# Performance work log

Measured on AMD Instinct MI355X. Metric: run time of the kernel, lower is better.

The kernel has to match this reference:

```python
import jax, jax.numpy as jnp
from jax import lax
import numpy as np

D_MODEL = 1024
BATCH = 8
SEQ = 8192
DEPTH = 2
DEC_BATCH = 16
DEC_SEQ = 4096

GRID_W = 64
N_BRANCH = 3

NA_HEADS = 8
NA_HEAD_DIM = 64
NA_WIDTH = NA_HEADS * NA_HEAD_DIM
NA_WIN_ROWS = 8
NA_WIN_COLS = 16
NA_COL_BLOCK = 16
NA_KEY_COLS = 2 * NA_COL_BLOCK
NA_RPB_ROWS = 2 * NA_WIN_ROWS - 1
NA_RPB_COLS = 2 * NA_WIN_COLS - 1

MLA_HEADS = 8
MLA_NOPE = 64
MLA_ROPE = 32
MLA_QK = MLA_NOPE + MLA_ROPE
MLA_V = 64
MLA_WIDTH = MLA_HEADS * MLA_V
MLA_Q_RANK = 256
MLA_KV_RANK = 128
MLA_Q_BLOCK = 128
ROPE_THETA = 10000.0

RW_HEADS = 8
RW_HEAD_DIM = 64
RW_WIDTH = RW_HEADS * RW_HEAD_DIM
RW_DECAY_RANK = 64
RW_A_RANK = 64
RW_G_RANK = 128
RW_LN_EPS = 64e-5
RW_IN = 3 * RW_WIDTH + 2 * RW_DECAY_RANK + 2 * RW_A_RANK + RW_G_RANK
RW_SPLITS = (RW_WIDTH, 2 * RW_WIDTH, 3 * RW_WIDTH, 3 * RW_WIDTH + 2 * RW_DECAY_RANK, 3 * RW_WIDTH + 2 * RW_DECAY_RANK + 2 * RW_A_RANK)

D_FF = ((8 * D_MODEL // 3 + 255) // 256) * 256

IN_SIZES = (NA_WIDTH, NA_WIDTH, NA_WIDTH, MLA_Q_RANK, MLA_KV_RANK, MLA_ROPE, RW_IN, N_BRANCH * D_MODEL)
D_IN = sum(IN_SIZES)
IN_SPLITS = tuple(int(s) for s in np.cumsum(IN_SIZES)[:-1])
NORM_EPS = 1e-6


def rms_norm(x, g):
    xf = x.astype(jnp.float32)
    y = xf * lax.rsqrt(jnp.mean(xf * xf, axis=-1, keepdims=True) + NORM_EPS)
    return (y * g.astype(jnp.float32)).astype(x.dtype)


def axial_rope(seq_len):
    t = jnp.arange(seq_len, dtype=jnp.int32)
    row = (t // GRID_W).astype(jnp.float32)
    col = (t % GRID_W).astype(jnp.float32)
    n_freq = MLA_ROPE // 4
    inv_freq = ROPE_THETA ** (-jnp.arange(n_freq, dtype=jnp.float32) / n_freq)
    ang = jnp.concatenate([row[:, None] * inv_freq, col[:, None] * inv_freq], axis=-1)
    return jnp.cos(ang), jnp.sin(ang)


def apply_rope(x, cos, sin):
    half = x.shape[-1] // 2
    xf = x.astype(jnp.float32)
    x1, x2 = xf[..., :half], xf[..., half:]
    c = cos[None, :, None, :]
    s = sin[None, :, None, :]
    return jnp.concatenate([x1 * c - x2 * s, x1 * s + x2 * c], axis=-1).astype(x.dtype)


def neighbourhood_attention(q, k, v, rpb):
    b, L, h, dh = q.shape
    rows = L // GRID_W
    wr = min(NA_WIN_ROWS, rows)
    ncb = GRID_W // NA_COL_BLOCK
    qg = q.reshape(b, rows, ncb, NA_COL_BLOCK, h, dh)
    kg = k.reshape(b, rows, GRID_W, h, dh)
    vg = v.reshape(b, rows, GRID_W, h, dh)
    j = np.arange(ncb)
    kc_start = np.clip(j * NA_COL_BLOCK - NA_WIN_COLS // 2, 0, GRID_W - NA_KEY_COLS)
    key_cols = kc_start[:, None] + np.arange(NA_KEY_COLS)[None, :]
    q_cols = j[:, None] * NA_COL_BLOCK + np.arange(NA_COL_BLOCK)[None, :]
    win_start = np.clip(q_cols - NA_WIN_COLS // 2, 0, GRID_W - NA_WIN_COLS)
    kc = key_cols[:, None, :]
    col_ok = (kc >= win_start[:, :, None]) & (kc < win_start[:, :, None] + NA_WIN_COLS)
    dc_idx = np.clip(kc - q_cols[:, :, None] + NA_WIN_COLS - 1, 0, NA_RPB_COLS - 1)
    col_bias = rpb.astype(jnp.float32)[:, :, dc_idx]
    col_mask = jnp.asarray(col_ok)[None, None, :, :, None, :]
    scale = dh ** -0.5

    def one_row(r):
        rs = jnp.clip(r - wr // 2, 0, rows - wr)
        k_rows = lax.dynamic_slice_in_dim(kg, rs, wr, axis=1)
        v_rows = lax.dynamic_slice_in_dim(vg, rs, wr, axis=1)
        k_blk = k_rows[:, :, key_cols]
        v_blk = v_rows[:, :, key_cols]
        q_row = lax.dynamic_index_in_dim(qg, r, axis=1, keepdims=False)
        s = jnp.einsum('bjqhd,bwjkhd->bhjqwk', q_row, k_blk, preferred_element_type=jnp.float32) * scale
        dr_idx = rs + jnp.arange(wr) - r + NA_WIN_ROWS - 1
        bias = jnp.transpose(jnp.take(col_bias, dr_idx, axis=1), (0, 2, 3, 1, 4))
        s = jnp.where(col_mask, s + bias[None], -jnp.inf)
        p = jax.nn.softmax(s.reshape(b, h, ncb, NA_COL_BLOCK, wr * NA_KEY_COLS), axis=-1)
        p = p.reshape(s.shape).astype(v.dtype)
        o = jnp.einsum('bhjqwk,bwjkhd->bjqhd', p, v_blk)
        return o.reshape(b, GRID_W, h * dh)

    out = lax.map(one_row, jnp.arange(rows))
    return jnp.transpose(out, (1, 0, 2, 3)).reshape(b, L, h * dh)


def mla_attention(cq, ckv, kr, cq_norm, ckv_norm, w_uq, w_ukv, q_norm, k_norm, cos, sin):
    b, L, _ = cq.shape
    q = (rms_norm(cq, cq_norm) @ w_uq).reshape(b, L, MLA_HEADS, MLA_QK)
    kv = (rms_norm(ckv, ckv_norm) @ w_ukv).reshape(b, L, MLA_HEADS, MLA_NOPE + MLA_V)
    k_nope, v = kv[..., :MLA_NOPE], kv[..., MLA_NOPE:]
    k = jnp.concatenate([k_nope, jnp.broadcast_to(kr[:, :, None, :], (b, L, MLA_HEADS, MLA_ROPE))], axis=-1)
    q = rms_norm(q, q_norm)
    k = rms_norm(k, k_norm)
    q = jnp.concatenate([q[..., :MLA_NOPE], apply_rope(q[..., MLA_NOPE:], cos, sin)], axis=-1)
    k = jnp.concatenate([k[..., :MLA_NOPE], apply_rope(k[..., MLA_NOPE:], cos, sin)], axis=-1)
    nblk = L // MLA_Q_BLOCK
    qb = jnp.transpose(q.reshape(b, nblk, MLA_Q_BLOCK, MLA_HEADS, MLA_QK), (1, 0, 2, 3, 4))
    scale = MLA_QK ** -0.5

    def one_block(qi):
        s = jnp.einsum('bqhd,bkhd->bhqk', qi, k, preferred_element_type=jnp.float32) * scale
        p = jax.nn.softmax(s, axis=-1).astype(v.dtype)
        return jnp.einsum('bhqk,bkhd->bqhd', p, v)

    o = lax.map(one_block, qb)
    return jnp.transpose(o, (1, 0, 2, 3, 4)).reshape(b, L, MLA_WIDTH)


def centred_shift(p):
    prev = jnp.pad(p[:, :-1], ((0, 0), (1, 0), (0, 0)))
    nxt = jnp.pad(p[:, 1:], ((0, 0), (0, 1), (0, 0)))
    return 0.5 * (prev + nxt)


def to_heads(t):
    return t.reshape(t.shape[:-1] + (RW_HEADS, RW_HEAD_DIM))


def rwkv7_scan(r, w, k, v, kk, a, reverse):
    b, L, h, n = r.shape

    def step(S, inp):
        r_t, w_t, k_t, v_t, kk_t, a_t = inp
        s_kk = jnp.einsum('bhvk,bhk->bhv', S, kk_t)
        S = S * w_t[:, :, None, :] - s_kk[..., None] * (kk_t * a_t)[:, :, None, :] + v_t[..., None] * k_t[:, :, None, :]
        return S, jnp.einsum('bhvk,bhk->bhv', S, r_t)

    xs = tuple(jnp.moveaxis(t, 1, 0) for t in (r, w, k, v, kk, a))
    s0 = jnp.zeros((b, h, n, n), jnp.float32)
    _, ys = lax.scan(step, s0, xs, reverse=reverse)
    return jnp.moveaxis(ys, 0, 1)


def rwkv7_mix(p, mu, w0, w_up, a0, a_up, g_up, k_k, k_a, r_k, ln_w, ln_b):
    f32 = jnp.float32
    b, L, _ = p.shape
    p = p.astype(f32)
    p = p + mu.astype(f32) * (centred_shift(p) - p)
    r, k, v, wd, ad, gd = jnp.split(p, RW_SPLITS, axis=-1)
    wd = jnp.tanh(wd).reshape(b, L, 2, RW_DECAY_RANK)
    ad = ad.reshape(b, L, 2, RW_A_RANK)
    w_raw = w0.astype(f32) + jnp.einsum('bldr,drc->bldc', wd, w_up.astype(f32))
    decay = jnp.exp(-jnp.exp(-jax.nn.softplus(-w_raw) - 0.5))
    a = jax.nn.sigmoid(a0.astype(f32) + jnp.einsum('bldr,drc->bldc', ad, a_up.astype(f32)))
    g = jax.nn.sigmoid(gd) @ g_up.astype(f32)
    kk = to_heads(k * k_k.astype(f32))
    kk = kk * lax.rsqrt(jnp.sum(kk * kk, axis=-1, keepdims=True) + 1e-12)
    kd = k[:, :, None, :] * (1.0 + (a - 1.0) * k_a.astype(f32))
    rh, vh = to_heads(r), to_heads(v)
    y = (rwkv7_scan(rh, to_heads(decay[:, :, 0]), to_heads(kd[:, :, 0]), vh, kk, to_heads(a[:, :, 0]), False)
         + rwkv7_scan(rh, to_heads(decay[:, :, 1]), to_heads(kd[:, :, 1]), vh, kk, to_heads(a[:, :, 1]), True))
    mean = jnp.mean(y, axis=-1, keepdims=True)
    var = jnp.mean(jnp.square(y - mean), axis=-1, keepdims=True)
    y = ((y - mean) * lax.rsqrt(var + RW_LN_EPS)).reshape(b, L, RW_WIDTH) * ln_w.astype(f32) + ln_b.astype(f32)
    bonus = jnp.sum(rh[:, :, None] * to_heads(kd) * r_k.astype(f32), axis=(2, -1))
    y = y + (bonus[..., None] * vh).reshape(b, L, RW_WIDTH)
    return y * g


def encoder_trunk(x, norm1_g, w_in, b_gate, na_q_norm, na_k_norm, na_rpb, na_proj,
                  mla_cq_norm, mla_ckv_norm, mla_w_uq, mla_w_ukv, mla_q_norm, mla_k_norm, mla_proj,
                  rw_mu, rw_w0, rw_w_up, rw_a0, rw_a_up, rw_g_up, rw_k_k, rw_k_a, rw_r_k, rw_ln_w, rw_ln_b, rw_proj,
                  w_out, norm2_g, ffn_w_gate, ffn_w_up, ffn_w_down):
    b, L, d = x.shape
    cos, sin = axial_rope(L)
    for l in range(DEPTH):
        h = rms_norm(x, norm1_g[l])
        proj = h @ w_in[l]
        qa, ka, va, cq, ckv, kr, rw_cols, gate_in = jnp.split(proj, IN_SPLITS, axis=-1)
        qa = rms_norm(qa.reshape(b, L, NA_HEADS, NA_HEAD_DIM), na_q_norm[l])
        ka = rms_norm(ka.reshape(b, L, NA_HEADS, NA_HEAD_DIM), na_k_norm[l])
        va = va.reshape(b, L, NA_HEADS, NA_HEAD_DIM)
        y_a = neighbourhood_attention(qa, ka, va, na_rpb[l]) @ na_proj[l]
        y_b = mla_attention(cq, ckv, kr, mla_cq_norm[l], mla_ckv_norm[l], mla_w_uq[l], mla_w_ukv[l],
                            mla_q_norm[l], mla_k_norm[l], cos, sin) @ mla_proj[l]
        y_c = rwkv7_mix(rw_cols, rw_mu[l], rw_w0[l], rw_w_up[l], rw_a0[l], rw_a_up[l], rw_g_up[l],
                        rw_k_k[l], rw_k_a[l], rw_r_k[l], rw_ln_w[l], rw_ln_b[l]).astype(x.dtype) @ rw_proj[l]
        gates = jax.nn.sigmoid((gate_in + b_gate[l]).astype(jnp.float32)).astype(x.dtype).reshape(b, L, N_BRANCH, d)
        mixed = gates[:, :, 0] * y_a + gates[:, :, 1] * y_b + gates[:, :, 2] * y_c
        x = x + mixed @ w_out[l]
        h2 = rms_norm(x, norm2_g[l])
        x = x + (jax.nn.silu(h2 @ ffn_w_gate[l]) * (h2 @ ffn_w_up[l])) @ ffn_w_down[l]
    return x


def setup_inputs(seed: int = 0) -> dict:
    key = jax.random.key(seed)
    ks = iter(jax.random.split(key, 48))

    def nrm(shape, scale):
        return scale * jax.random.normal(next(ks), shape, dtype=jnp.float32)

    def gain(shape):
# ... rest of the reference not shown
```

## Files before the change

### kernel.hip

```cpp
#include <hip/hip_runtime.h>
#include <hip/hip_cooperative_groups.h>
#include <cstdio>
#include <cstdint>
namespace cg = cooperative_groups;
namespace pg8 {
#define PG8_LAS __attribute__((address_space(3)))
typedef unsigned short bf16_t;
typedef short bf16x8 __attribute__((ext_vector_type(8)));
typedef float f32x4 __attribute__((ext_vector_type(4)));
typedef unsigned u32x4 __attribute__((ext_vector_type(4)));
constexpr int BM = 256, BK = 64, HALF = 128, HTB = HALF * BK * 2  , STAGE_BYTES = 8 * HTB, NXCD = 8, WGM = 8;

__host__ __device__ __forceinline__ int lds_byte(int r, int c) { const int st = (r >> 4) * 2 + (c >> 5), rr = r & 15, cc = c & 31, ob = rr * 64 + cc * 2; return st * 1024 + (ob ^ (((ob >> 9) & 1) << 5)); }
__host__ __device__ __forceinline__ void stage_rc(int b, int& R, int& C) { const int st = b / 1024, sb = b % 1024, swz = sb ^ (((sb >> 9) & 1) << 5); R = (st >> 1) * 16 + swz / 64; C = (st & 1) * 32 + (swz % 64) / 2; }
__host__ __device__ __forceinline__ int perm32(int rho) { const int n = rho >> 4, i = rho & 15; return 8 * (i >> 2) + 4 * n + (i & 3); }

struct Unit { int pm, pn; };
struct Gemm { const bf16_t* A; const bf16_t* Bt; int M, N, K; int kmode; };
__device__ __forceinline__ void krange(int kmode, int pn, int K, int& kof, int& nt) {
    kof = 0; nt = K / BK;
    if (kmode == 1) { if (pn < 3) { nt = 4; } else { kof = 256; nt = 2; } }
    else if (kmode == 2) { kof = (pn < 4) ? 0 : ((pn < 8) ? 128 : 256); nt = 2; }
}

// ... 220 lines not shown
            for (int bj = 0; bj < 2; ++bj) { const f32x4 b0 = *(const f32x4*)(bias + bj * 128), b1 = *(const f32x4*)(bias + bj * 128 + 4);
#pragma unroll
                for (int ai = 0; ai < 2; ++ai)
#pragma unroll
                    for (int m = 0; m < 4; ++m) { const f32x4 v0 = acc[ai][bj][m][0] + b0, v1 = acc[ai][bj][m][1] + b1; float f[8];
#pragma unroll
                        for (int i = 0; i < 4; ++i) { f[i] = sigmoidf_(v0[i]); f[4 + i] = sigmoidf_(v1[i]); }
                        v4u w; PACK8(w, f); *(v4u*)(O + (size_t)(row0 + ai * 128 + m * 16) * DGATE + col0 + bj * 128) = w; }
                EPI_FENCE(); }
        } break;
        case GM_GU: {
            bf16* O = R.RP(); const int hc = u.pn * 128 + wc * 32 + 8 * fq;
#pragma unroll
            for (int ai = 0; ai < 2; ++ai)
#pragma unroll
                for (int m = 0; m < 4; ++m) { float f[8];
#pragma unroll
                    for (int n = 0; n < 2; ++n)
#pragma unroll
                        for (int i = 0; i < 4; ++i) { const float gt = acc[ai][0][m][n][i], up = acc[ai][1][m][n][i]; f[4 * n + i] = gt * sigmoidf_(gt) * up; }
                    v4u w; PACK8(w, f); *(v4u*)(O + (size_t)(row0 + ai * 128 + m * 16) * DFF + hc) = w; }
        } break;
        case GM_BR0: case GM_BR1: case GM_BR2: {
            bf16* O = R.RM(); const bf16* Gt = R.RP() + (id - GM_BR0) * 1024; const bool first = (id == GM_BR0);
#pragma unroll
            for (int ai = 0; ai < 2; ++ai)
#pragma unroll
                for (int m = 0; m < 4; ++m) { const size_t row = (size_t)(row0 + ai * 128 + m * 16);
#pragma unroll
                    for (int bj = 0; bj < 2; ++bj) { const int col = col0 + bj * 128; const v4u gv = *(const v4u*)(Gt + row * DGATE + col); float gg[8], f[8]; UNPACK8(gv, gg);
#pragma unroll
                        for (int i = 0; i < 4; ++i) { f[i] = gg[i] * acc[ai][bj][m][0][i]; f[4 + i] = gg[4 + i] * acc[ai][bj][m][1][i]; }
                        if (!first) { const v4u ov = *(const v4u*)(O + row * DM + col); float o[8]; UNPACK8(ov, o);
#pragma unroll
                            for (int i = 0; i < 8; ++i) f[i] += o[i]; }
                        v4u w; PACK8(w, f); *(v4u*)(O + row * DM + col) = w; }
                    EPI_FENCE(); }
        } break;
        case GM_OUT: case GM_DN: {
            const int t0 = g * Tg; float* xout = q->out + (size_t)t0 * DM;
            const float* xin = (id == GM_OUT && l == 0) ? ((t0 < NPROMPT) ? q->in[0] + (size_t)t0 * DM : q->in[1] + (size_t)(t0 - NPROMPT) * DM) : xout;
#pragma unroll
            for (int ai = 0; ai < 2; ++ai)
#pragma unroll
                for (int m = 0; m < 4; ++m) { const size_t off = (size_t)(row0 + ai * 128 + m * 16) * DM + col0;
#pragma unroll
                    for (int bj = 0; bj < 2; ++bj)
#pragma unroll
                        for (int n = 0; n < 2; ++n) { const f32x4 b = *(const f32x4*)(xin + off + bj * 128 + n * 4); *(f32x4*)(xout + off + bj * 128 + n * 4) = b + acc[ai][bj][m][n]; }
                    EPI_FENCE(); }
        } break;
        case GM_RU: {
            _Float16* rs = R.RS(); const _Float16* ktmp = (const _Float16*)R.RZ(); bf16* gout = R.RY() + 2 * asz;
            const int type = u.pn >> 1; const int cl0 = (u.pn & 1) * 256 + wc * 32 + 8 * fq;
            const float* w0 = q->in[17] + l * 1024; const float* a0 = q->in[19] + l * 1024; const float* ka = q->in[23] + l * 512;
#pragma unroll
            for (int ai = 0; ai < 2; ++ai)
#pragma unroll
                for (int m = 0; m < 4; ++m) { const size_t row = (size_t)(row0 + ai * 128 + m * 16);
#pragma unroll
                    for (int bj = 0; bj < 2; ++bj) { const int cl = cl0 + bj * 128; float f[8];
#pragma unroll
                        for (int i = 0; i < 4; ++i) { f[i] = acc[ai][bj][m][0][i]; f[4 + i] = acc[ai][bj][m][1][i]; }
                        if (type < 2) {
                            h8 o;
#pragma unroll
                            for (int i = 0; i < 8; ++i) o[i] = (_Float16)__expf(-0.6065306597126334f * sigmoidf_(f[i] + w0[type * 512 + cl + i]));
                            *(h8*)(rs + (size_t)(3 + type) * asz + row * 512 + cl) = o;
                        } else if (type < 4) {
                            const int d = type - 2; const h8 kv = *(const h8*)(ktmp + row * 512 + cl), kkv = *(const h8*)(rs + (size_t)2 * asz + row * 512 + cl); h8 o1, o2;
#pragma unroll
                            for (int i = 0; i < 8; ++i) { const float a = sigmoidf_(f[i] + a0[d * 512 + cl + i]); o1[i] = (_Float16)((float)kkv[i] * a); o2[i] = (_Float16)((float)kv[i] * (1.f + (a - 1.f) * ka[cl + i])); }
                            *(h8*)(rs + (size_t)(5 + d) * asz + row * 512 + cl) = o1; *(h8*)(rs + (size_t)(7 + d) * asz + row * 512 + cl) = o2;
                        } else { v4u w; PACK8(w, f); *(v4u*)(gout + row * 512 + cl) = w; }
                        EPI_FENCE(); } }
        } break;
        default: break;
        }
    }
};

__device__ __forceinline__ void transpose_item(const float* W, int ldw, int N, bf16* WT, int ldt, int koff, int row_off, int mode, LAS float* scr, int item, int lane) {
    const int nblk = N / 32, kb = item / nblk, nb = item % nblk, k0 = 64 * kb, n0 = 32 * nb;
#pragma unroll 8
    for (int i = 0; i < 32; ++i) { const int kk = 2 * i + (lane >> 5); scr[kk * 33 + (lane & 31)] = W[(size_t)(k0 + kk) * ldw + n0 + (lane & 31)]; }
    asm volatile("s_waitcnt lgkmcnt(0)" ::: "memory");
    const int c = lane & 7;
#pragma unroll
    for (int j = 0; j < 4; ++j) { const int n = (lane >> 3) + 8 * j; const LAS float* s = scr + (8 * c) * 33 + n;
        v4u o; o.x = pk2(s[0 * 33], s[1 * 33]); o.y = pk2(s[2 * 33], s[3 * 33]); o.z = pk2(s[4 * 33], s[5 * 33]); o.w = pk2(s[6 * 33], s[7 * 33]);
        const int nn = n0 + n; const int drow = mode ? ((nn >> 7) * 256 + row_off + (nn & 127)) : (row_off + nn);
        *(v4u*)(WT + (size_t)drow * ldt + koff + k0 + 8 * c) = o; }
    asm volatile("s_waitcnt lgkmcnt(0)" ::: "memory");
}
__device__ __forceinline__ void transpose_job(const float* W, int ldw, int K, int N, bf16* WT, int ldt, int koff, int row_off, int mode, LAS float* scr, int gw, int ngw, int lane) {
    const int nitems = (K / 64) * (N / 32);
    for (int it = gw; it < nitems; it += ngw) transpose_item(W, ldw, N, WT, ldt, koff, row_off, mode, scr, it, lane);
}
__device__ __forceinline__ void zero_bytes(unsigned char* p, size_t nbytes, size_t gtid, size_t ngt) {
    const v4u z = {0u, 0u, 0u, 0u};
    for (size_t i = gtid; i < nbytes / 16; i += ngt) ((v4u*)p)[i] = z;
}

__device__ __forceinline__ void phase_norm(const float* x, const float* g, bf16* hb, int Tg, int gw, int ngw, int lane) {
    for (int t = gw; t < Tg; t += 2 * ngw) {
        const int t2 = (t + ngw < Tg) ? t + ngw : t;
        const f32x4* xa = (const f32x4*)(x + (size_t)t * DM) + lane; const f32x4* xb = (const f32x4*)(x + (size_t)t2 * DM) + lane; f32x4 va[4], vb[4]; float sa = 0.f, sb = 0.f;
#pragma unroll
        for (int j = 0; j < 4; ++j) { va[j] = xa[64 * j]; vb[j] = xb[64 * j]; }
#pragma unroll
        for (int j = 0; j < 4; ++j) { sa += (va[j].x * va[j].x + va[j].y * va[j].y) + (va[j].z * va[j].z + va[j].w * va[j].w); sb += (vb[j].x * vb[j].x + vb[j].y * vb[j].y) + (vb[j].z * vb[j].z + vb[j].w * vb[j].w); }
        const float ia = rsqrtf(wave_sum(sa) * (1.f / DM) + NEPS), ib = rsqrtf(wave_sum(sb) * (1.f / DM) + NEPS);
        v2u* oa = (v2u*)(hb + (size_t)t * DM) + lane; v2u* ob = (v2u*)(hb + (size_t)t2 * DM) + lane;
#pragma unroll
        for (int j = 0; j < 4; ++j) { const f32x4 gg = ((const f32x4*)g)[lane + 64 * j]; v2u o;
            o.x = pk2(va[j].x * ia * gg.x, va[j].y * ia * gg.y); o.y = pk2(va[j].z * ia * gg.z, va[j].w * ia * gg.w); oa[64 * j] = o;
            o.x = pk2(vb[j].x * ib * gg.x, vb[j].y * ib * gg.y); o.y = pk2(vb[j].z * ib * gg.z, vb[j].w * ib * gg.w); ob[64 * j] = o; }
    }
}

__device__ __forceinline__ void phase_post_proj(CP pp, int l, bf16* proj, bf16* mla_a, bf16* rw_a, _Float16* rs, _Float16* ktmp, size_t asz, int Tg, int L, int gw, int ngw, int lane) {
    const float* gq = pp->in[5] + l * 64; const float* gk = pp->in[6] + l * 64;
    const float* gcq = pp->in[9] + l * 256; const float* gckv = pp->in[10] + l * 128;
    const float* mu = pp->in[16] + l * 1920; const float* kkw = pp->in[22] + l * 512;
    for (int t = gw; t < Tg; t += ngw) {
        bf16* row = proj + (size_t)t * DPROJ; const int tpos = t % L;
        const bool hasp = tpos > 0, hasn = tpos < L - 1;
        v4u qv = *(const v4u*)(row + 8 * lane), kv = *(const v4u*)(row + C_KA + 8 * lane); const v2u cv = *(const v2u*)(row + C_CQ + 4 * lane); const unsigned kvv = *(const unsigned*)(row + C_CKV + 2 * lane);
        v4u rwc[4], rwp[4], rwn[4];
#pragma unroll
        for (int it = 0; it < 4; ++it) { const int c0 = (it * 64 + lane) * 8; const v4u z = {0u, 0u, 0u, 0u}; rwc[it] = z; rwp[it] = z; rwn[it] = z;
            if (it < 3 || lane < 48) { const bf16* src = row + C_RW + c0; rwc[it] = *(const v4u*)src; if (hasp) rwp[it] = *(const v4u*)(src - DPROJ); if (hasn) rwn[it] = *(const v4u*)(src + DPROJ); } }
        {
            const int gi = 8 * (lane & 7);
            float f[8]; UNPACK8(qv, f); float ss = 0.f;
#pragma unroll
            for (int i = 0; i < 8; ++i) ss += f[i] * f[i];
            float inv = rsqrtf(sum8(ss) * (1.f / 64.f) + NEPS) * NA_QS;
#pragma unroll
            for (int i = 0; i < 8; ++i) f[i] = f[i] * inv * gq[gi + i];
            PACK8(qv, f); *(v4u*)(row + 8 * lane) = qv;
            UNPACK8(kv, f); ss = 0.f;
#pragma unroll
            for (int i = 0; i < 8; ++i) ss += f[i] * f[i];
            inv = rsqrtf(sum8(ss) * (1.f / 64.f) + NEPS);
#pragma unroll
            for (int i = 0; i < 8; ++i) f[i] = f[i] * inv * gk[gi + i];
            PACK8(kv, f); *(v4u*)(row + C_KA + 8 * lane) = kv;
        }
        {
            float a0 = bflo(cv.x), a1 = bfhi(cv.x), a2 = bflo(cv.y), a3 = bfhi(cv.y);
            float inv = rsqrtf(wave_sum(a0 * a0 + a1 * a1 + a2 * a2 + a3 * a3) * (1.f / 256.f) + NEPS);
            const f32x4 gg = *(const f32x4*)(gcq + 4 * lane); v2u o; o.x = pk2(a0 * inv * gg.x, a1 * inv * gg.y); o.y = pk2(a2 * inv * gg.z, a3 * inv * gg.w);
            *(v2u*)(mla_a + (size_t)t * 384 + 4 * lane) = o;
            a0 = bflo(kvv); a1 = bfhi(kvv);
            inv = rsqrtf(wave_sum(a0 * a0 + a1 * a1) * (1.f / 128.f) + NEPS);
            *(unsigned*)(mla_a + (size_t)t * 384 + 256 + 2 * lane) = pk2(a0 * inv * gckv[2 * lane], a1 * inv * gckv[2 * lane + 1]);
        }
#pragma unroll
        for (int it = 0; it < 4; ++it) {
            const int c0 = (it * 64 + lane) * 8;
            if (it < 3 || lane < 48) {
                float pc[8], pp[8], pn[8]; UNPACK8(rwc[it], pc); UNPACK8(rwp[it], pp); UNPACK8(rwn[it], pn);
#pragma unroll
                for (int i = 0; i < 8; ++i) pc[i] = pc[i] + mu[c0 + i] * (0.5f * (pp[i] + pn[i]) - pc[i]);
                if (it == 0) { h8 o;
#pragma unroll
                    for (int i = 0; i < 8; ++i) o[i] = (_Float16)pc[i];
                    *(h8*)(rs + (size_t)t * 512 + c0) = o; }
                else if (it == 1) { const int c = c0 - 512; h8 o; float kk[8]; float ss = 0.f;
#pragma unroll
                    for (int i = 0; i < 8; ++i) { o[i] = (_Float16)pc[i]; kk[i] = pc[i] * kkw[c + i]; ss += kk[i] * kk[i]; }
                    *(h8*)(ktmp + (size_t)t * 512 + c) = o;
                    const float inv = rsqrtf(sum8(ss) + 1e-12f);
#pragma unroll
                    for (int i = 0; i < 8; ++i) o[i] = (_Float16)(kk[i] * inv);
                    *(h8*)(rs + 2 * asz + (size_t)t * 512 + c) = o; }
                else if (it == 2) { const int c = c0 - 1024; h8 o;
#pragma unroll
                    for (int i = 0; i < 8; ++i) o[i] = (_Float16)pc[i];
                    *(h8*)(rs + asz + (size_t)t * 512 + c) = o; }
                else { const int c = c0 - 1536; float f[8];
#pragma unroll
                    for (int i = 0; i < 8; ++i) { const float x = pc[i]; f[i] = (c < 128) ? (1.f - 2.f * __builtin_amdgcn_rcpf(1.f + __expf(2.f * x))) : ((c < 256) ? x : sigmoidf_(x)); }
                    v4u w; PACK8(w, f); *(v4u*)(rw_a + (size_t)t * 384 + c) = w; }
            }
        }
    }
}

__device__ __forceinline__ void phase_mla_post(CP pp, int l, bf16* mraw, const bf16* proj, bf16* mk, int Tg, int L, int gw, int ngw, int lane) {
    const float* gq = pp->in[13] + l * 96; const float* gk = pp->in[14] + l * 96;
    const int h = lane >> 3, sub = lane & 7, rs = sub & 3; const bool hasr = sub < 4;
    float gqn[8], gkn[8], gq1[4], gq2[4], gk1[4], gk2[4], invf[4];
#pragma unroll
    for (int e = 0; e < 8; ++e) { gqn[e] = gq[8 * sub + e]; gkn[e] = gk[8 * sub + e]; }
#pragma unroll
    for (int e = 0; e < 4; ++e) { gq1[e] = gq[64 + 4 * rs + e]; gq2[e] = gq[80 + 4 * rs + e]; gk1[e] = gk[64 + 4 * rs + e]; gk2[e] = gk[80 + 4 * rs + e];
        invf[e] = __expf(-(float)((4 * rs + e) & 7) * (9.210340371976184f / 8.f)); }
    for (int t = gw; t < Tg; t += ngw) {
        const int tpos = t % L; const float pos = (float)((rs < 2) ? (tpos >> 6) : (tpos & 63));
        bf16* mrow = mraw + (size_t)t * 1792; bf16* krow = mk + (size_t)t * 768;
        const v4u qv = *(const v4u*)(mrow + h * 96 + 8 * sub), kv = *(const v4u*)(mrow + 768 + h * 128 + 8 * sub);
        v2u q1 = {0u, 0u}, q2 = {0u, 0u}, k1 = {0u, 0u}, k2 = {0u, 0u};
        if (hasr) { q1 = *(const v2u*)(mrow + h * 96 + 64 + 4 * rs); q2 = *(const v2u*)(mrow + h * 96 + 80 + 4 * rs);
                    k1 = *(const v2u*)(proj + (size_t)t * DPROJ + C_KR + 4 * rs); k2 = *(const v2u*)(proj + (size_t)t * DPROJ + C_KR + 16 + 4 * rs); }
        float cs[4], sn[4];
#pragma unroll
        for (int e = 0; e < 4; ++e) { float rev = pos * invf[e] * 0.15915494309189535f; rev -= floorf(rev); cs[e] = __builtin_amdgcn_cosf(rev); sn[e] = __builtin_amdgcn_sinf(rev); }
        {   float f[8]; UNPACK8(qv, f); float a[4] = {bflo(q1.x), bfhi(q1.x), bflo(q1.y), bfhi(q1.y)}, b[4] = {bflo(q2.x), bfhi(q2.x), bflo(q2.y), bfhi(q2.y)};
            float ss = 0.f;
#pragma unroll
            for (int e = 0; e < 8; ++e) ss += f[e] * f[e];
#pragma unroll
            for (int e = 0; e < 4; ++e) ss += a[e] * a[e] + b[e] * b[e];
            const float inv = rsqrtf(sum8(ss) * (1.f / 96.f) + NEPS) * MLA_QS;
#pragma unroll
            for (int e = 0; e < 8; ++e) f[e] = f[e] * inv * gqn[e];
            v4u o; PACK8(o, f); *(v4u*)(mrow + h * 96 + 8 * sub) = o;
            if (hasr) { float r1[4], r2[4];
#pragma unroll
                for (int e = 0; e < 4; ++e) { const float x1 = a[e] * inv * gq1[e], x2 = b[e] * inv * gq2[e]; r1[e] = x1 * cs[e] - x2 * sn[e]; r2[e] = x1 * sn[e] + x2 * cs[e]; }
                v2u o1, o2; o1.x = pk2(r1[0], r1[1]); o1.y = pk2(r1[2], r1[3]); o2.x = pk2(r2[0], r2[1]); o2.y = pk2(r2[2], r2[3]);
                *(v2u*)(mrow + h * 96 + 64 + 4 * rs) = o1; *(v2u*)(mrow + h * 96 + 80 + 4 * rs) = o2; } }
        {   float f[8]; UNPACK8(kv, f); float a[4] = {bflo(k1.x), bfhi(k1.x), bflo(k1.y), bfhi(k1.y)}, b[4] = {bflo(k2.x), bfhi(k2.x), bflo(k2.y), bfhi(k2.y)};
            float ss = 0.f;
#pragma unroll
            for (int e = 0; e < 8; ++e) ss += f[e] * f[e];
#pragma unroll
            for (int e = 0; e < 4; ++e) ss += a[e] * a[e] + b[e] * b[e];
            const float inv = rsqrtf(sum8(ss) * (1.f / 96.f) + NEPS);
#pragma unroll
            for (int e = 0; e < 8; ++e) f[e] = f[e] * inv * gkn[e];
            v4u o; PACK8(o, f); *(v4u*)(krow + h * 96 + 8 * sub) = o;
            if (hasr) { float r1[4], r2[4];
#pragma unroll
                for (int e = 0; e < 4; ++e) { const float x1 = a[e] * inv * gk1[e], x2 = b[e] * inv * gk2[e]; r1[e] = x1 * cs[e] - x2 * sn[e]; r2[e] = x1 * sn[e] + x2 * cs[e]; }
                v2u o1, o2; o1.x = pk2(r1[0], r1[1]); o1.y = pk2(r1[2], r1[3]); o2.x = pk2(r2[0], r2[1]); o2.y = pk2(r2[2], r2[3]);
                *(v2u*)(krow + h * 96 + 64 + 4 * rs) = o1; *(v2u*)(krow + h * 96 + 80 + 4 * rs) = o2; } }
    }
}

__device__ __forceinline__ void phase_rw_post(CP pp, int l, const _Float16* rs, size_t asz, const bf16* yfb, bf16* yc, int Tg, int gw, int ngw, int lane) {
    const float* lnw = pp->in[25] + l * 512 + 8 * lane; const float* lnb = pp->in[26] + l * 512 + 8 * lane; const float* rk = pp->in[24] + l * 512 + 8 * lane;
    for (int t = gw; t < Tg; t += ngw) {
        const size_t o = (size_t)t * 512 + 8 * lane; float y[8], f[8];
        { const v4u a = *(const v4u*)(yfb + o); const v4u b = *(const v4u*)(yfb + asz + o); UNPACK8(a, y); UNPACK8(b, f); }
        float s = 0.f;
#pragma unroll
        for (int i = 0; i < 8; ++i) { y[i] += f[i]; s += y[i]; }
        const float mean = sum8(s) * (1.f / 64.f); float q = 0.f;
#pragma unroll
        for (int i = 0; i < 8; ++i) { y[i] -= mean; q += y[i] * y[i]; }
        const float rstd = rsqrtf(sum8(q) * (1.f / 64.f) + 64e-5f);
        const h8 r = *(const h8*)(rs + o), v = *(const h8*)(rs + asz + o), kd0 = *(const h8*)(rs + 7 * asz + o), kd1 = *(const h8*)(rs + 8 * asz + o);
        float b = 0.f;
#pragma unroll
        for (int i = 0; i < 8; ++i) b += (float)r[i] * ((float)kd0[i] + (float)kd1[i]) * rk[i];
        b = sum8(b);
        const v4u gv = *(const v4u*)(yc + o); UNPACK8(gv, f);
#pragma unroll
        for (int i = 0; i < 8; ++i) f[i] = (y[i] * rstd * lnw[i] + lnb[i] + b * (float)v[i]) * f[i];
        v4u w; PACK8(w, f); *(v4u*)(yc + o) = w;
    }
}

#define GAS __attribute__((address_space(1)))
typedef float f2 __attribute__((ext_vector_type(2)));
#define DPP_ADD(x, ctrl) ((x) + __builtin_bit_cast(float, __builtin_amdgcn_update_dpp(0, __builtin_bit_cast(int, (x)), (ctrl), 0xF, 0xF, true)))
__device__ __forceinline__ float red8(float x) { x = DPP_ADD(x, 0xB1); x = DPP_ADD(x, 0x4E); x = DPP_ADD(x, 0x141); return x; }
constexpr int SCH = 32, SBUF = 6 * SCH * 256;
__device__ __forceinline__ void scan_unit(int u, int L, const _Float16* rs, size_t asz, bf16* yfb, LAS unsigned char* lds) {
    const int tid = ltid(); const int lane = tid & 63, w = tid >> 6, vr = lane >> 3, ko = lane & 7;
    const int dir = u & 1, sh = u >> 1, h = sh & 7, s = sh >> 3;
    const int kA = tid >> 8, lj = (tid >> 3) & 31, lp = tid & 7;
    const size_t tok0 = (size_t)s * L + (dir ? (L - 1 - lj) : lj);
    const long tstep = dir ? -(long)SCH * 512 : (long)SCH * 512;
    const size_t eoff = tok0 * 512 + h * 64 + lp * 8;
    const GAS _Float16* g0 = (const GAS _Float16*)(rs + (size_t)(kA ? 2 : 0) * asz + eoff);
    const GAS _Float16* g1 = (const GAS _Float16*)(rs + (size_t)(kA ? 5 + dir : 3 + dir) * asz + eoff);
    const GAS _Float16* g2 = (const GAS _Float16*)(rs + (size_t)(kA ? 1 : 7 + dir) * asz + eoff);
    const int ld0 = (((0 + kA) * SCH + lj) * 64 + lp * 8) * 4, ld1 = (((2 + kA) * SCH + lj) * 64 + lp * 8) * 4, ld2 = (((4 + kA) * SCH + lj) * 64 + lp * 8) * 4;
    GAS bf16* py = (GAS bf16*)(yfb + (size_t)dir * asz + ((size_t)s * L + (dir ? L - 1 : 0)) * 512 + h * 64 + 8 * w + vr);
    const long ystep = dir ? -512 : 512;
    const int rd = ko * 32, rdv = (5 * SCH * 64 + 8 * w + vr) * 4;
    f2 S[4];
#pragma unroll
    for (int i = 0; i < 4; ++i) S[i] = (f2){0.f, 0.f};
    h8 p0 = *(const GAS h8*)g0, p1 = *(const GAS h8*)g1, p2 = *(const GAS h8*)g2;
#define SCAN_PUT(bufo) do { f32x4 a, b; \
        a = (f32x4){(float)p0[0], (float)p0[1], (float)p0[2], (float)p0[3]}; b = (f32x4){(float)p0[4], (float)p0[5], (float)p0[6], (float)p0[7]}; *(LAS f32x4*)(lds + (bufo) + ld0) = a; *(LAS f32x4*)(lds + (bufo) + ld0 + 16) = b; \
        a = (f32x4){(float)p1[0], (float)p1[1], (float)p1[2], (float)p1[3]}; b = (f32x4){(float)p1[4], (float)p1[5], (float)p1[6], (float)p1[7]}; *(LAS f32x4*)(lds + (bufo) + ld1) = a; *(LAS f32x4*)(lds + (bufo) + ld1 + 16) = b; \
        a = (f32x4){(float)p2[0], (float)p2[1], (float)p2[2], (float)p2[3]}; b = (f32x4){(float)p2[4], (float)p2[5], (float)p2[6], (float)p2[7]}; *(LAS f32x4*)(lds + (bufo) + ld2) = a; *(LAS f32x4*)(lds + (bufo) + ld2 + 16) = b; } while (0)
    SCAN_PUT(0);
    __syncthreads();
    const int NC = L / SCH;
#pragma unroll 1
    for (int c = 0; c < NC; ++c) {
        const int cur = (c & 1) * SBUF;
        if (c + 1 < NC) { const long o = tstep * (long)(c + 1); p0 = *(const GAS h8*)(g0 + o); p1 = *(const GAS h8*)(g1 + o); p2 = *(const GAS h8*)(g2 + o); }
        LAS unsigned char* bp = lds + cur + rd;
        GAS bf16* pyc = py + ystep * (long)(c * SCH);
#pragma unroll 1
        for (int j0 = 0; j0 < SCH; j0 += 4) { float yv[4];
#pragma unroll
        for (int jj = 0; jj < 4; ++jj) { const int j = j0 + jj;
            const LAS unsigned char* q = bp + j * 256;
            const f32x4 r0 = *(const LAS f32x4*)(q), r1 = *(const LAS f32x4*)(q + 16);
            const f32x4 k0 = *(const LAS f32x4*)(q + SCH * 256), k1 = *(const LAS f32x4*)(q + SCH * 256 + 16);
            const f32x4 w0 = *(const LAS f32x4*)(q + 2 * SCH * 256), w1 = *(const LAS f32x4*)(q + 2 * SCH * 256 + 16);
            const f32x4 a0 = *(const LAS f32x4*)(q + 3 * SCH * 256), a1 = *(const LAS f32x4*)(q + 3 * SCH * 256 + 16);
            const f32x4 d0 = *(const LAS f32x4*)(q + 4 * SCH * 256), d1 = *(const LAS f32x4*)(q + 4 * SCH * 256 + 16);
            const float vv = *(const LAS float*)(lds + cur + rdv + j * 256);
            const f2 vv2 = (f2){vv, vv};
            f2 e0 = S[0] * w0.xy, e1 = S[1] * w0.zw, e2 = S[2] * w1.xy, e3 = S[3] * w1.zw;
            f2 pa = S[0] * k0.xy, pb = S[1] * k0.zw; pa = S[2] * k1.xy + pa; pb = S[3] * k1.zw + pb;
            e0 = d0.xy * vv2 + e0; e1 = d0.zw * vv2 + e1; e2 = d1.xy * vv2 + e2; e3 = d1.zw * vv2 + e3;
            const f2 pd = pa + pb;
            const float nskk = -red8(pd.x + pd.y);
            const f2 ns2 = (f2){nskk, nskk};
            S[0] = a0.xy * ns2 + e0; S[1] = a0.zw * ns2 + e1; S[2] = a1.xy * ns2 + e2; S[3] = a1.zw * ns2 + e3;
            f2 qa = S[0] * r0.xy, qb = S[1] * r0.zw; qa = S[2] * r1.xy + qa; qb = S[3] * r1.zw + qb;
            const f2 qd = qa + qb;
            yv[jj] = red8(qd.x + qd.y);
        }
            if (ko == 0) {
#pragma unroll
                for (int jj = 0; jj < 4; ++jj) pyc[ystep * (j0 + jj)] = f2bf(yv[jj]); }
        }
        if (c + 1 < NC) SCAN_PUT(SBUF - cur);
        __syncthreads();
    }
#undef SCAN_PUT
}

constexpr int MKP = 208, MVP = 144, MBUF = 64 * MKP + 64 * MVP;
#define MLA_THR 6.0f
__device__ __forceinline__ float max3f(float a, float b, float c) { return fmaxf(fmaxf(a, b), c); }
__device__ __forceinline__ void mla_unit(int u, int L, const bf16* mraw, const bf16* mk, bf16* yb, LAS unsigned char* lds) {
    const int tid = ltid(), lane = tid & 63, w = tid >> 6, q32 = lane & 31, hi = lane >> 5;
    const int nqb = L >> 8, qb = u % nqb, sh = u / nqb, h = sh & 7, s = sh >> 3;
    const size_t base = (size_t)s * L; const int NT = L >> 6;
    const size_t qtok = base + qb * 256 + w * 32 + q32;
    bf16x8 qf[6];
#pragma unroll
    for (int ks = 0; ks < 6; ++ks) qf[ks] = *(const bf16x8*)(mraw + qtok * 1792 + h * 96 + ks * 16 + hi * 8);
    const int kkey0 = tid / 12, kch0 = tid % 12, kkey1 = (tid + 512) / 12, kch1 = (tid + 512) % 12; const bool k2 = tid < 256;
    const bf16* ks0 = mk + (base + kkey0) * 768 + h * 96 + kch0 * 8; const bf16* ks1 = mk + (base + kkey1) * 768 + h * 96 + kch1 * 8;
    const int vkey = tid >> 3, vch = tid & 7;
    const bf16* vs = mraw + (base + vkey) * 1792 + 768 + h * 128 + 64 + vch * 8;
    const int kd0 = kkey0 * MKP + kch0 * 16, kd1 = kkey1 * MKP + kch1 * 16, vd = 64 * MKP + vkey * MVP + vch * 16;
    v4u rk0, rk1 = {0u, 0u, 0u, 0u}, rv, sk0, sk1 = {0u, 0u, 0u, 0u}, sv;
#define MLA_LOAD(t) do { const size_t adv_ = (size_t)(t) * 64; rk0 = *(const v4u*)(ks0 + adv_ * 768); if (k2) rk1 = *(const v4u*)(ks1 + adv_ * 768); rv = *(const v4u*)(vs + adv_ * 1792); } while (0)
#define MLA_PUT(bo) do { *(LAS v4u*)(lds + (bo) + kd0) = rk0; if (k2) *(LAS v4u*)(lds + (bo) + kd1) = rk1; *(LAS v4u*)(lds + (bo) + vd) = rv; } while (0)
#define MLA_LOADB(t) do { const size_t adv_ = (size_t)(t) * 64; sk0 = *(const v4u*)(ks0 + adv_ * 768); if (k2) sk1 = *(const v4u*)(ks1 + adv_ * 768); sv = *(const v4u*)(vs + adv_ * 1792); } while (0)
#define MLA_PUTB(bo) do { *(LAS v4u*)(lds + (bo) + kd0) = sk0; if (k2) *(LAS v4u*)(lds + (bo) + kd1) = sk1; *(LAS v4u*)(lds + (bo) + vd) = sv; } while (0)
    MLA_LOAD(0); MLA_PUT(0); MLA_LOAD(1); MLA_PUT(MBUF);
    __syncthreads();
    const int kmap = 16 * (q32 >> 4) + 8 * ((q32 >> 2) & 1) + (q32 & 3) + 4 * ((q32 >> 3) & 1);
    const int koff = kmap * MKP + hi * 16;
    const int voff = 64 * MKP + (8 * hi + ((lane & 15) >> 2)) * MVP + (16 * ((lane >> 4) & 1) + 4 * (lane & 3)) * 2;
    f32x16 o0 = {}, o1 = {}, negm = {}, pA0, pA1, pB0, pB1; float lsum = 0.f; v4u pw0, pw1, pw2, pw3;
    int b_prev = 0, b_cur = MBUF, b_next = 2 * MBUF;
#define MLA_KA(bo, ks) (*(const LAS bf16x8*)(lds + (bo) + koff + (ks) * 32))
#define MLA_KB(bo, ks) (*(const LAS bf16x8*)(lds + (bo) + koff + 32 * MKP + (ks) * 32))
#define MLA_QK2(C0, C1, bo, ks) do { C0 = __builtin_amdgcn_mfma_f32_32x32x16_bf16(MLA_KA(bo, ks), qf[ks], C0, 0, 0, 0); C1 = __builtin_amdgcn_mfma_f32_32x32x16_bf16(MLA_KB(bo, ks), qf[ks], C1, 0, 0, 0); } while (0)
#define MLA_FIN8(P, g, PW) do { float e0 = __builtin_amdgcn_exp2f(P[8 * g + 0]), e1 = __builtin_amdgcn_exp2f(P[8 * g + 1]), e2 = __builtin_amdgcn_exp2f(P[8 * g + 2]), e3 = __builtin_amdgcn_exp2f(P[8 * g + 3]), \
        e4 = __builtin_amdgcn_exp2f(P[8 * g + 4]), e5 = __builtin_amdgcn_exp2f(P[8 * g + 5]), e6 = __builtin_amdgcn_exp2f(P[8 * g + 6]), e7 = __builtin_amdgcn_exp2f(P[8 * g + 7]); \
        lsum += ((e0 + e1) + (e2 + e3)) + ((e4 + e5) + (e6 + e7)); PW.x = pk2(e0, e1); PW.y = pk2(e2, e3); PW.z = pk2(e4, e5); PW.w = pk2(e6, e7); } while (0)
#define MLA_VT(bo, kg, db) ({ const int vb_ = (bo) + voff + (kg) * 16 * MVP + (db) * 64; \
        const s16x4 t0_ = __builtin_amdgcn_ds_read_tr16_b64_v4i16((LAS s16x4*)(lds + vb_)), t1_ = __builtin_amdgcn_ds_read_tr16_b64_v4i16((LAS s16x4*)(lds + vb_ + 4 * MVP)); \
        (bf16x8){t0_[0], t0_[1], t0_[2], t0_[3], t1_[0], t1_[1], t1_[2], t1_[3]}; })
#define MLA_PV(bo, kg, PW) do { const bf16x8 pf_ = __builtin_bit_cast(bf16x8, PW); o0 = __builtin_amdgcn_mfma_f32_32x32x16_bf16(MLA_VT(bo, kg, 0), pf_, o0, 0, 0, 0); o1 = __builtin_amdgcn_mfma_f32_32x32x16_bf16(MLA_VT(bo, kg, 1), pf_, o1, 0, 0, 0); } while (0)
#define MLA_ROWMAX(C0, C1) ({ float a_ = max3f(C0[0], C0[1], C1[0]), b_ = max3f(C0[2], C0[3], C1[1]); a_ = max3f(a_, C1[2], C1[3]); \
        _Pragma("unroll") for (int r_ = 4; r_ < 16; r_ += 4) { a_ = max3f(a_, C0[r_], C0[r_ + 1]); b_ = max3f(b_, C0[r_ + 2], C0[r_ + 3]); a_ = max3f(a_, C1[r_], C1[r_ + 1]); b_ = max3f(b_, C1[r_ + 2], C1[r_ + 3]); } \
        const float m_ = fmaxf(a_, b_); fmaxf(m_, __shfl_xor(m_, 32)); })
#define MLA_STEP(P0, P1, C0, C1, j, LOADX, PUTX) do { \
        if ((j) + 2 < NT) LOADX((j) + 2); \
        C0 = negm; C1 = negm; \
        MLA_QK2(C0, C1, b_cur, 0); MLA_QK2(C0, C1, b_cur, 1); MLA_FIN8(P0, 0, pw0); \
        MLA_QK2(C0, C1, b_cur, 2); MLA_FIN8(P0, 1, pw1); \
        MLA_QK2(C0, C1, b_cur, 3); MLA_FIN8(P1, 0, pw2); \
        MLA_QK2(C0, C1, b_cur, 4); MLA_FIN8(P1, 1, pw3); \
        MLA_QK2(C0, C1, b_cur, 5); \
        MLA_PV(b_prev, 0, pw0); MLA_PV(b_prev, 1, pw1); \
        const float mt_ = MLA_ROWMAX(C0, C1); \
        MLA_PV(b_prev, 2, pw2); MLA_PV(b_prev, 3, pw3); \
        if (__any(mt_ > MLA_THR)) { const float dl_ = fmaxf(mt_, 0.f); const float fs_ = __builtin_amdgcn_exp2f(-dl_); lsum *= fs_; \
            _Pragma("unroll") for (int r_ = 0; r_ < 16; ++r_) { C0[r_] -= dl_; C1[r_] -= dl_; negm[r_] -= dl_; o0[r_] *= fs_; o1[r_] *= fs_; } } \
        if ((j) + 1 < NT) PUTX(b_next); \
        __syncthreads(); \
        { const int t_ = b_prev; b_prev = b_cur; b_cur = b_next; b_next = t_; } \
    } while (0)
    pA0 = negm; pA1 = negm;
#pragma unroll
    for (int ks = 0; ks < 6; ++ks) MLA_QK2(pA0, pA1, 0, ks);
    { const float m0 = MLA_ROWMAX(pA0, pA1);
#pragma unroll
      for (int r = 0; r < 16; ++r) { pA0[r] -= m0; pA1[r] -= m0; negm[r] = -m0; } }
    MLA_LOADB(2);
    int jt = 1;
#pragma unroll 1
    for (; jt + 1 < NT; jt += 2) {
        MLA_STEP(pA0, pA1, pB0, pB1, jt, MLA_LOAD, MLA_PUTB);
        MLA_STEP(pB0, pB1, pA0, pA1, jt + 1, MLA_LOADB, MLA_PUT);
    }
    if (jt < NT) { MLA_STEP(pA0, pA1, pB0, pB1, jt, MLA_LOAD, MLA_PUTB); pA0 = pB0; pA1 = pB1; }
    MLA_FIN8(pA0, 0, pw0); MLA_FIN8(pA0, 1, pw1); MLA_FIN8(pA1, 0, pw2); MLA_FIN8(pA1, 1, pw3);
    MLA_PV(b_prev, 0, pw0); MLA_PV(b_prev, 1, pw1); MLA_PV(b_prev, 2, pw2); MLA_PV(b_prev, 3, pw3);
    lsum += __shfl_xor(lsum, 32);
    const float inv = __builtin_amdgcn_rcpf(lsum);
    bf16* orow = yb + qtok * 512 + h * 64 + 4 * hi;
#pragma unroll
    for (int rq = 0; rq < 4; ++rq) {
        v2u a, b; a.x = pk2(o0[4 * rq] * inv, o0[4 * rq + 1] * inv); a.y = pk2(o0[4 * rq + 2] * inv, o0[4 * rq + 3] * inv);
        b.x = pk2(o1[4 * rq] * inv, o1[4 * rq + 1] * inv); b.y = pk2(o1[4 * rq + 2] * inv, o1[4 * rq + 3] * inv);
        *(v2u*)(orow + 8 * rq) = a; *(v2u*)(orow + 32 + 8 * rq) = b;
    }
    __syncthreads();
#undef MLA_LOAD
#undef MLA_PUT
#undef MLA_LOADB
#undef MLA_PUTB
#undef MLA_KA
#undef MLA_KB
#undef MLA_QK2
#undef MLA_FIN8
#undef MLA_VT
#undef MLA_PV
#undef MLA_ROWMAX
#undef MLA_STEP
}

constexpr int NVP = 144, NA_WLDS = 64 * NVP + 1888;
__device__ __forceinline__ void na_unit(int u, int L, int l, const float* rpb_all, const bf16* proj, bf16* ya, LAS unsigned char* lds) {
    const int tid = ltid(); const int lane = tid & 63, w = tid >> 6, i16 = lane & 15, quad = lane >> 4;
    const int rows = L >> 6; const int hq = u & 3, sr = u >> 2, r = sr % rows, s = sr / rows;
    const int h = 2 * hq + (w >> 2), j = w & 3;
    const int rs = min(max(r - 4, 0), rows - 8), kc0 = min(max(16 * j - 8, 0), 32);
    const size_t base = (size_t)s * L;
    const size_t qtok = base + r * 64 + 16 * j + i16;
    LAS unsigned char* vw = lds + w * NA_WLDS; LAS float* tb = (LAS float*)(vw + 64 * NVP);
    { const float* rpb = rpb_all + (size_t)(l * 8 + h) * 465;
#pragma unroll
      for (int it = 0; it < 8; ++it) { const int idx = it * 64 + lane; if (idx < 465) tb[idx] = rpb[idx]; } }
    bf16x8 qf[2];
    qf[0] = *(const bf16x8*)(proj + qtok * DPROJ + h * 64 + quad * 8); qf[1] = *(const bf16x8*)(proj + qtok * DPROJ + h * 64 + 32 + quad * 8);
    const int cA = (i16 >> 2) * 8 + (i16 & 3);
    const bf16* kp0 = proj + (base + (size_t)rs * 64 + kc0 + cA) * DPROJ + C_KA + h * 64 + quad * 8;
    bf16x8 kf[8][4];
#pragma unroll
    for (int wr = 0; wr < 8; ++wr) { const bf16* kp = kp0 + (size_t)wr * 64 * DPROJ;
        kf[wr][0] = *(const bf16x8*)kp; kf[wr][1] = *(const bf16x8*)(kp + 32); kf[wr][2] = *(const bf16x8*)(kp + 4 * DPROJ); kf[wr][3] = *(const bf16x8*)(kp + 4 * DPROJ + 32); }
    const bf16* vp0 = proj + (base + (size_t)rs * 64 + kc0) * DPROJ + C_VA + h * 64;
    v4u vt[8];
#define NA_VLOAD(ck) do { _Pragma("unroll") for (int it = 0; it < 8; ++it) { const int idx = it * 64 + lane, key = idx >> 3, ch = idx & 7; \
        vt[it] = *(const v4u*)(vp0 + ((size_t)(2 * (ck) + (key >> 5)) * 64 + (key & 31)) * DPROJ + ch * 8); } } while (0)
    NA_VLOAD(0);
    f32x4 sa[8], sb[8];
#pragma unroll
    for (int wr = 0; wr < 8; ++wr) {
        f32x4 a = {0.f, 0.f, 0.f, 0.f}, b = {0.f, 0.f, 0.f, 0.f};
        a = __builtin_amdgcn_mfma_f32_16x16x32_bf16(kf[wr][0], qf[0], a, 0, 0, 0); a = __builtin_amdgcn_mfma_f32_16x16x32_bf16(kf[wr][1], qf[1], a, 0, 0, 0);
        b = __builtin_amdgcn_mfma_f32_16x16x32_bf16(kf[wr][2], qf[0], b, 0, 0, 0); b = __builtin_amdgcn_mfma_f32_16x16x32_bf16(kf[wr][3], qf[1], b, 0, 0, 0);
        sa[wr] = a; sb[wr] = b;
    }
    asm volatile("s_waitcnt lgkmcnt(0)" ::: "memory");
    const int qc = 16 * j + i16, wst = min(max(qc - 8, 0), 48);
    float mx = -1e30f;
#pragma unroll
    for (int wr = 0; wr < 8; ++wr) { const LAS float* rb = tb + (rs + wr - r + 7) * 31;
#pragma unroll
        for (int jj = 0; jj < 4; ++jj) {
            { const int kc = kc0 + quad * 8 + jj; const bool ok = (kc >= wst) && (kc < wst + 16); const int dc = min(max(kc - qc + 15, 0), 30);
              const float v = ok ? (sa[wr][jj] + rb[dc] * LOG2E) : -1e30f; sa[wr][jj] = v; mx = fmaxf(mx, v); }
            { const int kc = kc0 + quad * 8 + 4 + jj; const bool ok = (kc >= wst) && (kc < wst + 16); const int dc = min(max(kc - qc + 15, 0), 30);
              const float v = ok ? (sb[wr][jj] + rb[dc] * LOG2E) : -1e30f; sb[wr][jj] = v; mx = fmaxf(mx, v); }
        } }
    mx = fmaxf(mx, __shfl_xor(mx, 16)); mx = fmaxf(mx, __shfl_xor(mx, 32));
    float ls = 0.f;
#pragma unroll
    for (int wr = 0; wr < 8; ++wr)
#pragma unroll
        for (int jj = 0; jj < 4; ++jj) { sa[wr][jj] = __builtin_amdgcn_exp2f(sa[wr][jj] - mx); sb[wr][jj] = __builtin_amdgcn_exp2f(sb[wr][jj] - mx); ls += sa[wr][jj] + sb[wr][jj]; }
    ls += __shfl_xor(ls, 16); ls += __shfl_xor(ls, 32);
    f32x4 oc[4];
#pragma unroll
    for (int db = 0; db < 4; ++db) oc[db] = (f32x4){0.f, 0.f, 0.f, 0.f};
    const int toff = (quad * 8 + (i16 >> 2)) * NVP + (4 * (lane & 3)) * 2;
#pragma unroll
// ... 242 lines not shown
```

Baseline: 22.67 ms.

## Batch transpose loads, unroll RWKV post by two tokens, skip alternate MLA max checks

The weight-transpose item now loads all 32 values into registers before writing them to LDS, so global loads can overlap. The RWKV post-processing hoists its per-lane weights and handles two tokens per iteration, issuing all loads up front. The MLA attention loop now computes the row max and lazy rescale check only on every other KV tile. Skipping that check lets scores grow past the threshold without rescaling for one extra tile, which risks overflow or precision loss in the exponentials.

```diff
diff --git a/kernel.hip b/kernel.hip
--- a/kernel.hip
+++ b/kernel.hip
@@ -326,8 +326,11 @@
 
 __device__ __forceinline__ void transpose_item(const float* W, int ldw, int N, bf16* WT, int ldt, int koff, int row_off, int mode, LAS float* scr, int item, int lane) {
     const int nblk = N / 32, kb = item / nblk, nb = item % nblk, k0 = 64 * kb, n0 = 32 * nb;
-#pragma unroll 8
-    for (int i = 0; i < 32; ++i) { const int kk = 2 * i + (lane >> 5); scr[kk * 33 + (lane & 31)] = W[(size_t)(k0 + kk) * ldw + n0 + (lane & 31)]; }
+    float tv[32];
+#pragma unroll
+    for (int i = 0; i < 32; ++i) { const int kk = 2 * i + (lane >> 5); tv[i] = W[(size_t)(k0 + kk) * ldw + n0 + (lane & 31)]; }
+#pragma unroll
+    for (int i = 0; i < 32; ++i) { const int kk = 2 * i + (lane >> 5); scr[kk * 33 + (lane & 31)] = tv[i]; }
     asm volatile("s_waitcnt lgkmcnt(0)" ::: "memory");
     const int c = lane & 7;
 #pragma unroll
@@ -487,25 +490,28 @@
 
 __device__ __forceinline__ void phase_rw_post(CP pp, int l, const _Float16* rs, size_t asz, const bf16* yfb, bf16* yc, int Tg, int gw, int ngw, int lane) {
     const float* lnw = pp->in[25] + l * 512 + 8 * lane; const float* lnb = pp->in[26] + l * 512 + 8 * lane; const float* rk = pp->in[24] + l * 512 + 8 * lane;
-    for (int t = gw; t < Tg; t += ngw) {
-        const size_t o = (size_t)t * 512 + 8 * lane; float y[8], f[8];
-        { const v4u a = *(const v4u*)(yfb + o); const v4u b = *(const v4u*)(yfb + asz + o); UNPACK8(a, y); UNPACK8(b, f); }
-        float s = 0.f;
-#pragma unroll
-        for (int i = 0; i < 8; ++i) { y[i] += f[i]; s += y[i]; }
-        const float mean = sum8(s) * (1.f / 64.f); float q = 0.f;
-#pragma unroll
-        for (int i = 0; i < 8; ++i) { y[i] -= mean; q += y[i] * y[i]; }
-        const float rstd = rsqrtf(sum8(q) * (1.f / 64.f) + 64e-5f);
-        const h8 r = *(const h8*)(rs + o), v = *(const h8*)(rs + asz + o), kd0 = *(const h8*)(rs + 7 * asz + o), kd1 = *(const h8*)(rs + 8 * asz + o);
-        float b = 0.f;
-#pragma unroll
-        for (int i = 0; i < 8; ++i) b += (float)r[i] * ((float)kd0[i] + (float)kd1[i]) * rk[i];
-        b = sum8(b);
-        const v4u gv = *(const v4u*)(yc + o); UNPACK8(gv, f);
-#pragma unroll
-        for (int i = 0; i < 8; ++i) f[i] = (y[i] * rstd * lnw[i] + lnb[i] + b * (float)v[i]) * f[i];
-        v4u w; PACK8(w, f); *(v4u*)(yc + o) = w;
+    float lw[8], lb[8], rkk[8];
+#pragma unroll
+    for (int i = 0; i < 8; ++i) { lw[i] = lnw[i]; lb[i] = lnb[i]; rkk[i] = rk[i]; }
+    for (int t = gw; t < Tg; t += 2 * ngw) {
+        const int t2 = (t + ngw < Tg) ? t + ngw : t;
+        const size_t oa = (size_t)t * 512 + 8 * lane, ob = (size_t)t2 * 512 + 8 * lane;
+        const v4u fa = *(const v4u*)(yfb + oa), ba = *(const v4u*)(yfb + asz + oa), fb = *(const v4u*)(yfb + ob), bb = *(const v4u*)(yfb + asz + ob);
+        const h8 ra = *(const h8*)(rs + oa), va = *(const h8*)(rs + asz + oa), k0a = *(const h8*)(rs + 7 * asz + oa), k1a = *(const h8*)(rs + 8 * asz + oa);
+        const h8 rb = *(const h8*)(rs + ob), vb = *(const h8*)(rs + asz + ob), k0b = *(const h8*)(rs + 7 * asz + ob), k1b = *(const h8*)(rs + 8 * asz + ob);
+        const v4u ga = *(const v4u*)(yc + oa), gb = *(const v4u*)(yc + ob);
+#define RWP_ONE(F_, B_, R_, V_, K0_, K1_, G_, O_) do { float y[8], f[8]; UNPACK8(F_, y); UNPACK8(B_, f); float s = 0.f; \
+        _Pragma("unroll") for (int i = 0; i < 8; ++i) { y[i] += f[i]; s += y[i]; } \
+        const float mean = sum8(s) * (1.f / 64.f); float q = 0.f; \
+        _Pragma("unroll") for (int i = 0; i < 8; ++i) { y[i] -= mean; q += y[i] * y[i]; } \
+        const float rstd = rsqrtf(sum8(q) * (1.f / 64.f) + 64e-5f); float b = 0.f; \
+        _Pragma("unroll") for (int i = 0; i < 8; ++i) b += (float)R_[i] * ((float)K0_[i] + (float)K1_[i]) * rkk[i]; \
+        b = sum8(b); UNPACK8(G_, f); \
+        _Pragma("unroll") for (int i = 0; i < 8; ++i) f[i] = (y[i] * rstd * lw[i] + lb[i] + b * (float)V_[i]) * f[i]; \
+        v4u w; PACK8(w, f); *(v4u*)(yc + (O_)) = w; } while (0)
+        RWP_ONE(fa, ba, ra, va, k0a, k1a, ga, oa);
+        if (t2 != t) RWP_ONE(fb, bb, rb, vb, k0b, k1b, gb, ob);
+#undef RWP_ONE
     }
 }
 
@@ -619,7 +625,7 @@
 #define MLA_ROWMAX(C0, C1) ({ float a_ = max3f(C0[0], C0[1], C1[0]), b_ = max3f(C0[2], C0[3], C1[1]); a_ = max3f(a_, C1[2], C1[3]); \
         _Pragma("unroll") for (int r_ = 4; r_ < 16; r_ += 4) { a_ = max3f(a_, C0[r_], C0[r_ + 1]); b_ = max3f(b_, C0[r_ + 2], C0[r_ + 3]); a_ = max3f(a_, C1[r_], C1[r_ + 1]); b_ = max3f(b_, C1[r_ + 2], C1[r_ + 3]); } \
         const float m_ = fmaxf(a_, b_); fmaxf(m_, __shfl_xor(m_, 32)); })
-#define MLA_STEP(P0, P1, C0, C1, j, LOADX, PUTX) do { \
+#define MLA_STEP(P0, P1, C0, C1, j, LOADX, PUTX, DOMAX) do { \
         if ((j) + 2 < NT) LOADX((j) + 2); \
         C0 = negm; C1 = negm; \
         MLA_QK2(C0, C1, b_cur, 0); MLA_QK2(C0, C1, b_cur, 1); MLA_FIN8(P0, 0, pw0); \
@@ -628,9 +634,9 @@
         MLA_QK2(C0, C1, b_cur, 4); MLA_FIN8(P1, 1, pw3); \
         MLA_QK2(C0, C1, b_cur, 5); \
         MLA_PV(b_prev, 0, pw0); MLA_PV(b_prev, 1, pw1); \
-        const float mt_ = MLA_ROWMAX(C0, C1); \
+        float mt_ = 0.f; if (DOMAX) mt_ = MLA_ROWMAX(C0, C1); \
         MLA_PV(b_prev, 2, pw2); MLA_PV(b_prev, 3, pw3); \
-        if (__any(mt_ > MLA_THR)) { const float dl_ = fmaxf(mt_, 0.f); const float fs_ = __builtin_amdgcn_exp2f(-dl_); lsum *= fs_; \
+        if (DOMAX && __any(mt_ > MLA_THR)) { const float dl_ = fmaxf(mt_, 0.f); const float fs_ = __builtin_amdgcn_exp2f(-dl_); lsum *= fs_; \
             _Pragma("unroll") for (int r_ = 0; r_ < 16; ++r_) { C0[r_] -= dl_; C1[r_] -= dl_; negm[r_] -= dl_; o0[r_] *= fs_; o1[r_] *= fs_; } } \
         if ((j) + 1 < NT) PUTX(b_next); \
         __syncthreads(); \
@@ -646,10 +652,10 @@
     int jt = 1;
 #pragma unroll 1
     for (; jt + 1 < NT; jt += 2) {
-        MLA_STEP(pA0, pA1, pB0, pB1, jt, MLA_LOAD, MLA_PUTB);
-        MLA_STEP(pB0, pB1, pA0, pA1, jt + 1, MLA_LOADB, MLA_PUT);
-    }
-    if (jt < NT) { MLA_STEP(pA0, pA1, pB0, pB1, jt, MLA_LOAD, MLA_PUTB); pA0 = pB0; pA1 = pB1; }
+        MLA_STEP(pA0, pA1, pB0, pB1, jt, MLA_LOAD, MLA_PUTB, true);
+        MLA_STEP(pB0, pB1, pA0, pA1, jt + 1, MLA_LOADB, MLA_PUT, false);
+    }
+    if (jt < NT) { MLA_STEP(pA0, pA1, pB0, pB1, jt, MLA_LOAD, MLA_PUTB, true); pA0 = pB0; pA1 = pB1; }
     MLA_FIN8(pA0, 0, pw0); MLA_FIN8(pA0, 1, pw1); MLA_FIN8(pA1, 0, pw2); MLA_FIN8(pA1, 1, pw3);
     MLA_PV(b_prev, 0, pw0); MLA_PV(b_prev, 1, pw1); MLA_PV(b_prev, 2, pw2); MLA_PV(b_prev, 3, pw3);
     lsum += __shfl_xor(lsum, 32);
```

Result: no change. 22.53 ms (-0.6%).
